# Kernel optimization log

Measured on AMD Instinct MI355X. Metric: run time of the kernel, lower is better.

The kernel has to match this reference:

```python
import jax, jax.numpy as jnp
from jax import lax

D_MODEL = 2048
BATCH = 4
SEQ = 4096
DEPTH = 4

GRID_W = 64
CTX_LEN = 256
N_MIXERS = 2
N_RET_LAYERS = (DEPTH + 1) // 2
N_MLA_LAYERS = DEPTH // 2

RET_HEADS = 8
RET_DK = D_MODEL // RET_HEADS
RET_DV = 2 * D_MODEL // RET_HEADS
RET_CHUNK = 128
RET_ROPE_BASE = 10000.0
GN_EPS = 1e-6

MLA_HEADS = 16
MLA_Q_LORA = 512
MLA_KV_LORA = 512
MLA_D_NOPE = 128
MLA_D_ROPE = 64
MLA_D_V = 128
MLA_Q_BLOCK = 128
MLA_SCALE = (MLA_D_NOPE + MLA_D_ROPE) ** -0.5
AXIAL_ROPE_BASE = 10000.0
RMS_EPS = 1e-6

FFN_HIDDEN = (((8 * D_MODEL + 2) // 3) + 255) // 256 * 256

DEEPNORM_ALPHA = (2 * DEPTH) ** 0.25
DEEPNORM_BETA = (8 * DEPTH) ** -0.25
LN_EPS = 1e-5


def layer_norm(x, g, b):
    xf = x.astype(jnp.float32)
    mu = jnp.mean(xf, axis=-1, keepdims=True)
    var = jnp.mean(jnp.square(xf - mu), axis=-1, keepdims=True)
    return ((xf - mu) * lax.rsqrt(var + LN_EPS) * g + b).astype(x.dtype)


def rms_norm(x, g):
    xf = x.astype(jnp.float32)
    return (xf * lax.rsqrt(jnp.mean(jnp.square(xf), axis=-1, keepdims=True) + RMS_EPS) * g).astype(x.dtype)


def rope_tables(pos, inv_freq):
    ang = pos.astype(jnp.float32)[:, None] * inv_freq[None, :]
    return jnp.cos(ang), jnp.sin(ang)


def apply_rope(x, cos, sin):
    x1, x2 = jnp.split(x, 2, axis=-1)
    c = cos[:, None, :]
    s = sin[:, None, :]
    return jnp.concatenate([x1 * c - x2 * s, x1 * s + x2 * c], axis=-1).astype(x.dtype)


def apply_rope_2d(x, row_cos, row_sin, col_cos, col_sin):
    xr, xc = jnp.split(x, 2, axis=-1)
    return jnp.concatenate([apply_rope(xr, row_cos, row_sin), apply_rope(xc, col_cos, col_sin)], axis=-1)


def modulation(cond, w, b):
    return jnp.split(jax.nn.silu(cond) @ w + b, 6, axis=-1)


def retention_chunkwise(q, k, v, log_gamma, s0):
    B, H, N, dk = q.shape
    dv = v.shape[-1]
    C = RET_CHUNK
    nc = N // C

    def to_chunks(t):
        return t.reshape(B, H, nc, C, t.shape[-1]).transpose(2, 0, 1, 3, 4)

    idx = jnp.arange(C, dtype=jnp.float32)
    diff = idx[:, None] - idx[None, :]
    intra = jnp.where(diff >= 0, jnp.exp(log_gamma[:, None, None] * jnp.maximum(diff, 0.0)), 0.0)
    q_dec = jnp.exp(log_gamma[:, None] * (idx + 1.0))[:, :, None]
    k_dec = jnp.exp(log_gamma[:, None] * (C - 1.0 - idx))[:, :, None]
    c_dec = jnp.exp(log_gamma * C)[:, None, None]

    def step(S, qkv):
        qc, kc, vc = qkv
        scores = jnp.einsum('bhid,bhjd->bhij', qc, kc) * intra
        o = jnp.einsum('bhij,bhjv->bhiv', scores, vc) + jnp.einsum('bhid,bhdv->bhiv', qc * q_dec, S)
        S = S * c_dec + jnp.einsum('bhjd,bhjv->bhdv', kc * k_dec, vc)
        return S, o

    S, o = lax.scan(step, s0, (to_chunks(q), to_chunks(k), to_chunks(v)))
    return o.transpose(1, 2, 0, 3, 4).reshape(B, H, N, dv), S


def head_group_norm(o):
    mu = jnp.mean(o, axis=-1, keepdims=True)
    var = jnp.mean(jnp.square(o - mu), axis=-1, keepdims=True)
    o = (o - mu) * lax.rsqrt(var + GN_EPS)
    B, H, N, dv = o.shape
    return o.transpose(0, 2, 1, 3).reshape(B, N, H * dv)


def retention_mixer(u_x, u_c, ret_cos, ret_sin, w_qkv, w_g, decay_logit, w_o, ctx_out):
    H, dk, dv = RET_HEADS, RET_DK, RET_DV

    def project(u):
        B, N, _ = u.shape
        q, k, v = jnp.split(u @ w_qkv, [H * dk, 2 * H * dk], axis=-1)
        return q.reshape(B, N, H, dk), k.reshape(B, N, H, dk) * (dk ** -0.5), v.reshape(B, N, H, dv)

    def heads_first(t):
        return t.astype(jnp.float32).transpose(0, 2, 1, 3)

    q_x, k_x, v_x = project(u_x)
    q_x = apply_rope(q_x, ret_cos, ret_sin)
    k_x = apply_rope(k_x, ret_cos, ret_sin)
    q_x, k_x, v_x = heads_first(q_x), heads_first(k_x), heads_first(v_x)
    q_c, k_c, v_c = project(u_c)
    q_c, k_c, v_c = heads_first(q_c), heads_first(k_c), heads_first(v_c)

    log_gamma = jax.nn.log_sigmoid(decay_logit.astype(jnp.float32))
    s0 = jnp.zeros((q_x.shape[0], H, dk, dv), jnp.float32)
    flip = lambda t: jnp.flip(t, axis=2)
    oc_f, sc_f = retention_chunkwise(q_c, k_c, v_c, log_gamma[0], s0)
    ox_f, _ = retention_chunkwise(q_x, k_x, v_x, log_gamma[0], sc_f)
    oc_b, sc_b = retention_chunkwise(flip(q_c), flip(k_c), flip(v_c), log_gamma[1], s0)
    ox_b, _ = retention_chunkwise(flip(q_x), flip(k_x), flip(v_x), log_gamma[1], sc_b)

    def combine(u, o_f, o_b):
        g_f, g_b = jnp.split(u @ w_g, 2, axis=-1)
        y = (jax.nn.silu(g_f) * head_group_norm(o_f).astype(u.dtype)
             + jax.nn.silu(g_b) * head_group_norm(o_b).astype(u.dtype))
        return y @ w_o

    y_x = combine(u_x, ox_f, flip(ox_b))
    y_c = combine(u_c, oc_f, flip(oc_b)) if ctx_out else None
    return y_x, y_c


def mla_attend(qn, qr, kn, kr, v):
    s = jnp.einsum('bqhd,bkhd->bhqk', qn, kn) + jnp.einsum('bqhd,bkd->bhqk', qr, kr)
    p = jax.nn.softmax(s.astype(jnp.float32) * MLA_SCALE, axis=-1)
    return jnp.einsum('bhqk,bkhd->bqhd', p.astype(v.dtype), v)


def mla_block_attention(qn, qr, kn, kr, v):
    B, N, H, _ = qn.shape
    nb = N // MLA_Q_BLOCK

    def blocks(t):
        return t.reshape(B, nb, MLA_Q_BLOCK, *t.shape[2:]).swapaxes(0, 1)

    o = lax.map(lambda qs: mla_attend(qs[0], qs[1], kn, kr, v), (blocks(qn), blocks(qr)))
    return o.swapaxes(0, 1).reshape(B, N, H, MLA_D_V)


def mla_mixer(u_x, u_c, row_cos, row_sin, col_cos, col_sin,
              w_dq, g_q, w_uq, w_dkv, g_kv, w_ukv, w_o, ctx_out):
    H, dn, dr, dv = MLA_HEADS, MLA_D_NOPE, MLA_D_ROPE, MLA_D_V

    def queries(u):
        B, N, _ = u.shape
        q = (rms_norm(u @ w_dq, g_q) @ w_uq).reshape(B, N, H, dn + dr)
        return q[..., :dn], q[..., dn:]

    def keys_values(u):
        B, N, _ = u.shape
        ckv = u @ w_dkv
        c_kv = rms_norm(ckv[..., :MLA_KV_LORA], g_kv)
        kr = ckv[..., MLA_KV_LORA:]
        kv = (c_kv @ w_ukv).reshape(B, N, H, dn + dv)
        return kv[..., :dn], kr, kv[..., dn:]

    qn_x, qr_x = queries(u_x)
    qr_x = apply_rope_2d(qr_x, row_cos, row_sin, col_cos, col_sin)
    kn_x, kr_x, v_x = keys_values(u_x)
    kr_x = apply_rope_2d(kr_x[:, :, None, :], row_cos, row_sin, col_cos, col_sin)[:, :, 0, :]
    kn_c, kr_c, v_c = keys_values(u_c)

    kn = jnp.concatenate([kn_x, kn_c], axis=1)
    kr = jnp.concatenate([kr_x, kr_c], axis=1)
    v = jnp.concatenate([v_x, v_c], axis=1)
    B, N, _ = u_x.shape
    o_x = mla_block_attention(qn_x, qr_x, kn, kr, v)
    y_x = o_x.reshape(B, N, H * dv) @ w_o
    y_c = None
    if ctx_out:
        qn_c, qr_c = queries(u_c)
        o_c = mla_attend(qn_c, qr_c, kn_c, kr_c, v_c)
        y_c = o_c.reshape(B, u_c.shape[1], H * dv) @ w_o
    return y_x, y_c


def swiglu(u, w_in, w_out):
    a, b = jnp.split(u @ w_in, 2, axis=-1)
    return (jax.nn.silu(a) * b) @ w_out


def setup_inputs(seed: int = 0) -> dict:
    key = jax.random.key(seed)
    ks = jax.random.split(key, 21)
    f32 = jnp.float32
    D, F = D_MODEL, FFN_HIDDEN

    def nrm(k, shape, scale):
        return jax.random.normal(k, shape, f32) * scale

    ret_qkv_w = 2 * RET_HEADS * RET_DK + RET_HEADS * RET_DV
    base_logit = jnp.log(2.0 ** (5.0 + jnp.arange(RET_HEADS, dtype=f32)) - 1.0)
    return {
        'x': nrm(ks[0], (BATCH, SEQ, D), 1.0),
        'c': nrm(ks[1], (BATCH, D), 1.0),
        'ctx': nrm(ks[2], (BATCH, CTX_LEN, D), 1.0),
        'c_ctx': nrm(ks[3], (D,), 1.0),
        'ada_w': nrm(ks[4], (DEPTH, D, 6 * D), 0.5 * D ** -0.5),
        'ada_b': nrm(ks[5], (DEPTH, 6 * D), 0.02),
        'ln_g': 1.0 + nrm(ks[6], (DEPTH, 2, D), 0.02),
        'ln_b': nrm(ks[7], (DEPTH, 2, D), 0.02),
        'ret_w_qkv': nrm(ks[8], (N_RET_LAYERS, D, ret_qkv_w), D ** -0.5),
        'ret_w_g': nrm(ks[9], (N_RET_LAYERS, D, 2 * RET_HEADS * RET_DV), D ** -0.5),
        'ret_decay_logit': base_logit + nrm(ks[10], (N_RET_LAYERS, 2, RET_HEADS), 0.1),
        'ret_w_o': nrm(ks[11], (N_RET_LAYERS, RET_HEADS * RET_DV, D), DEEPNORM_BETA * (RET_HEADS * RET_DV) ** -0.5),
        'mla_w_dq': nrm(ks[12], (N_MLA_LAYERS, D, MLA_Q_LORA), D ** -0.5),
        'mla_g_q': 1.0 + nrm(ks[13], (N_MLA_LAYERS, MLA_Q_LORA), 0.02),
        'mla_w_uq': nrm(ks[14], (N_MLA_LAYERS, MLA_Q_LORA, MLA_HEADS * (MLA_D_NOPE + MLA_D_ROPE)), MLA_Q_LORA ** -0.5),
        'mla_w_dkv': nrm(ks[15], (N_MLA_LAYERS, D, MLA_KV_LORA + MLA_D_ROPE), D ** -0.5),
        'mla_g_kv': 1.0 + nrm(ks[16], (N_MLA_LAYERS, MLA_KV_LORA), 0.02),
        'mla_w_ukv': nrm(ks[17], (N_MLA_LAYERS, MLA_KV_LORA, MLA_HEADS * (MLA_D_NOPE + MLA_D_V)), MLA_KV_LORA ** -0.5),
        'mla_w_o': nrm(ks[18], (N_MLA_LAYERS, MLA_HEADS * MLA_D_V, D), DEEPNORM_BETA * (MLA_HEADS * MLA_D_V) ** -0.5),
        'ffn_w_in': nrm(ks[19], (DEPTH, D, 2 * F), D ** -0.5),
        'ffn_w_out': nrm(ks[20], (DEPTH, F, D), DEEPNORM_BETA * F ** -0.5),
    }


def reference(x, c, ctx, c_ctx, ada_w, ada_b, ln_g, ln_b,
              ret_w_qkv, ret_w_g, ret_decay_logit, ret_w_o,
              mla_w_dq, mla_g_q, mla_w_uq, mla_w_dkv, mla_g_kv, mla_w_ukv, mla_w_o,
              ffn_w_in, ffn_w_out):
    N = x.shape[1]
    ROWS = N // GRID_W
    rows = jnp.repeat(jnp.arange(ROWS), GRID_W)
    cols = jnp.tile(jnp.arange(GRID_W), ROWS)
    t = jnp.arange(N)

    axial_dim = MLA_D_ROPE // 2
    axial_inv = AXIAL_ROPE_BASE ** (-jnp.arange(axial_dim // 2, dtype=jnp.float32) * 2.0 / axial_dim)
    row_cos, row_sin = rope_tables(rows, axial_inv)
    col_cos, col_sin = rope_tables(cols, axial_inv)
    ret_inv = RET_ROPE_BASE ** (-jnp.linspace(0.0, 1.0, RET_DK // 2, dtype=jnp.float32))
    ret_cos, ret_sin = rope_tables(t, ret_inv)

    h_x, h_c = x, ctx
    for i in range(DEPTH):
        ctx_out = i < DEPTH - 1
        sh_a, sc_a, g_a, sh_f, sc_f, g_f = [m[:, None, :] for m in modulation(c, ada_w[i], ada_b[i])]
        csh_a, csc_a, cg_a, csh_f, csc_f, cg_f = modulation(c_ctx, ada_w[i], ada_b[i])

        u_x = h_x * (1.0 + sc_a) + sh_a
        u_c = h_c * (1.0 + csc_a) + csh_a
        j = i // N_MIXERS
        if i % N_MIXERS == 0:
            y_x, y_c = retention_mixer(u_x, u_c, ret_cos, ret_sin, ret_w_qkv[j], ret_w_g[j],
                                       ret_decay_logit[j], ret_w_o[j], ctx_out)
# ... rest of the reference not shown
```

## Files before the change

### kernel.hip

```cpp
#include <hip/hip_runtime.h>
#include <cstdio>
#include <cstdint>
#define MK_LAUNCH_PER_PHASE 0
namespace pg8 {
#define PG8_LAS __attribute__((address_space(3)))
typedef unsigned short bf16_t;
typedef short bf16x8 __attribute__((ext_vector_type(8)));
typedef float f32x4 __attribute__((ext_vector_type(4)));
typedef unsigned u32x4 __attribute__((ext_vector_type(4)));
constexpr int BM = 256, BK = 64, HALF = 128, HTB = HALF * BK * 2  , STAGE_BYTES = 8 * HTB, NXCD = 8, WGM = 8;

__host__ __device__ __forceinline__ int lds_byte(int r, int c) { const int st = (r >> 4) * 2 + (c >> 5), rr = r & 15, cc = c & 31, ob = rr * 64 + cc * 2; return st * 1024 + (ob ^ (((ob >> 9) & 1) << 5)); }
__host__ __device__ __forceinline__ void stage_rc(int b, int& R, int& C) { const int st = b / 1024, sb = b % 1024, swz = sb ^ (((sb >> 9) & 1) << 5); R = (st >> 1) * 16 + swz / 64; C = (st & 1) * 32 + (swz % 64) / 2; }
__host__ __device__ __forceinline__ int perm32(int rho) { const int n = rho >> 4, i = rho & 15; return 8 * (i >> 2) + 4 * n + (i & 3); }

struct Unit { int pm, pn, k0, nt, ks; };
struct Gemm { const bf16_t* A; const bf16_t* Bt; int M, N, K; };

struct StaticOrder {
    int nM, nN, nwg, G, c;
    __host__ __device__ void init(int M, int N, int G_, int c_) { nM = M / BM; nN = N / BM; nwg = nM * nN; G = G_; c = c_; }
    __host__ __device__ bool next(int i, Unit& u) const {
        const long L = (long)i * G + c; if (L >= nwg) return false;
        int wgid = (int)L; { const int q = nwg / NXCD, r = nwg % NXCD, xcd = wgid % NXCD, off = wgid / NXCD; wgid = (xcd < r ? xcd * (q + 1) : r * (q + 1) + (xcd - r) * q) + off; }
// ... 464 lines not shown
                    if (rope) { const f32x4* cp = (const f32x4*)(acs + ((size_t)t * 32 + p0) * 2); const f32x4 c0 = cp[0], c1 = cp[1];
                        v0 = (f32x4){v0[0] * c0[0] - v0[1] * c0[1], v0[0] * c0[1] + v0[1] * c0[0], v0[2] * c0[2] - v0[3] * c0[3], v0[2] * c0[3] + v0[3] * c0[2]};
                        v1 = (f32x4){v1[0] * c1[0] - v1[1] * c1[1], v1[0] * c1[1] + v1[1] * c1[0], v1[2] * c1[2] - v1[3] * c1[3], v1[2] * c1[3] + v1[3] * c1[2]}; }
                    v4u w; w.x = cvt_pk_bf16(v0[0], v0[1]); w.y = cvt_pk_bf16(v0[2], v0[3]); w.z = cvt_pk_bf16(v1[0], v1[1]); w.w = cvt_pk_bf16(v1[2], v1[3]);
                    *(v4u*)(QB + (size_t)r * 3072 + col) = w; } }
    }
};

__device__ __forceinline__ int srccol(int mode, int n, int halfn) {
    if (mode == 1) { if (n >= 4096) return n; const int d = n & 255; return (n & ~255) + ((d & 1) ? 128 + (d >> 1) : (d >> 1)); }
    if (mode == 2) { const int t = n >> 8, r = n & 255; return (r < 128) ? t * 128 + r : halfn + t * 128 + (r - 128); }
    if (mode == 4) { const int h = n / 192, d = n - h * 192; if (d < 128) return n; const int p = d - 128, hf = p >> 5, dd = p & 31; return h * 192 + 128 + hf * 32 + ((dd & 1) ? 16 + (dd >> 1) : (dd >> 1)); }
    if (mode == 5) { const int hf = n >> 5, dd = n & 31; return 512 + hf * 32 + ((dd & 1) ? 16 + (dd >> 1) : (dd >> 1)); }
    return n;
}
struct CvtJob { const float* W; bf16* WT; int ldw, K, Nd, mode, halfn; const float* kscale; };
template <bool KS> __device__ __forceinline__ void transpose_item(const CvtJob& J, LAS float* scr, int item, int lane) {
    const int nblk = J.Nd / 32, kb = item / nblk, nb = item - kb * nblk, k0 = 64 * kb, n0 = 32 * nb;
    const int sc = srccol(J.mode, n0 + (lane & 31), J.halfn);
#pragma unroll
    for (int i = 0; i < 32; ++i) { const int kk = 2 * i + (lane >> 5); float w = J.W[(size_t)(k0 + kk) * J.ldw + sc]; if (KS) w *= J.kscale[k0 + kk]; scr[kk * 33 + (lane & 31)] = w; }
    LDS_WAIT(); asm volatile("" ::: "memory");
    const int c = lane & 7;
#pragma unroll
    for (int j = 0; j < 4; ++j) { const int n = (lane >> 3) + 8 * j; const LAS float* s = scr + (8 * c) * 33 + n;
        v4u o; o.x = cvt_pk_bf16(s[0 * 33], s[1 * 33]); o.y = cvt_pk_bf16(s[2 * 33], s[3 * 33]); o.z = cvt_pk_bf16(s[4 * 33], s[5 * 33]); o.w = cvt_pk_bf16(s[6 * 33], s[7 * 33]);
        *(v4u*)(J.WT + (size_t)(n0 + n) * J.K + k0 + 8 * c) = o; }
    LDS_WAIT(); asm volatile("" ::: "memory");
}

struct Args { const float* in[21]; float* out; unsigned char* ws; int ph_lo, ph_hi; };
enum { I_X = 0, I_C, I_CTX, I_CCTX, I_ADAW, I_ADAB, I_LNG, I_LNB, I_RWQKV, I_RWG, I_RDEC, I_RWO, I_MWDQ, I_MGQ, I_MWUQ, I_MWDKV, I_MGKV, I_MWUKV, I_MWO, I_FWIN, I_FWOUT };

__device__ __forceinline__ CvtJob cvt_job(const Args& a, int j) {
    unsigned char* ws = a.ws; CvtJob J; J.mode = 0; J.halfn = 0; J.kscale = nullptr;
    if (j < 6) { const int l = j / 3, k = j - 3 * l;
        if (k == 0) { J.W = a.in[I_RWQKV] + (size_t)l * 2048 * 8192; J.WT = (bf16*)(ws + WS_WQKV) + (size_t)l * 8192 * 2048; J.ldw = 8192; J.K = 2048; J.Nd = 8192; J.mode = 1; }
        else if (k == 1) { J.W = a.in[I_RWG] + (size_t)l * 2048 * 8192; J.WT = (bf16*)(ws + WS_WG) + (size_t)l * 8192 * 2048; J.ldw = 8192; J.K = 2048; J.Nd = 8192; J.mode = 2; J.halfn = 4096; }
        else { J.W = a.in[I_RWO] + (size_t)l * 4096 * 2048; J.WT = (bf16*)(ws + WS_WOR) + (size_t)l * 2048 * 4096; J.ldw = 2048; J.K = 4096; J.Nd = 2048; }
    } else if (j < 18) { const int jj = j - 6, l = jj / 6, k = jj - 6 * l; bf16* wd = (bf16*)(ws + WS_WD) + (size_t)l * 1280 * 2048;
        if (k == 0) { J.W = a.in[I_MWDQ] + (size_t)l * 2048 * 512; J.WT = wd; J.ldw = 512; J.K = 2048; J.Nd = 512; }
        else if (k == 1) { J.W = a.in[I_MWDKV] + (size_t)l * 2048 * 576; J.WT = wd + (size_t)512 * 2048; J.ldw = 576; J.K = 2048; J.Nd = 512; }
        else if (k == 2) { J.W = a.in[I_MWDKV] + (size_t)l * 2048 * 576; J.WT = wd + (size_t)1024 * 2048; J.ldw = 576; J.K = 2048; J.Nd = 64; J.mode = 5; }
        else if (k == 3) { J.W = a.in[I_MWUQ] + (size_t)l * 512 * 3072; J.WT = (bf16*)(ws + WS_WUQ) + (size_t)l * 3072 * 512; J.ldw = 3072; J.K = 512; J.Nd = 3072; J.mode = 4; J.kscale = a.in[I_MGQ] + (size_t)l * 512; }
        else if (k == 4) { J.W = a.in[I_MWUKV] + (size_t)l * 512 * 4096; J.WT = (bf16*)(ws + WS_WUKV) + (size_t)l * 4096 * 512; J.ldw = 4096; J.K = 512; J.Nd = 4096; J.kscale = a.in[I_MGKV] + (size_t)l * 512; }
        else { J.W = a.in[I_MWO] + (size_t)l * 2048 * 2048; J.WT = (bf16*)(ws + WS_WOM) + (size_t)l * 2048 * 2048; J.ldw = 2048; J.K = 2048; J.Nd = 2048; }
    } else { const int jj = j - 18, l = jj >> 1;
        if ((jj & 1) == 0) { J.W = a.in[I_FWIN] + (size_t)l * 2048 * 11264; J.WT = (bf16*)(ws + WS_WIN) + (size_t)l * 11264 * 2048; J.ldw = 11264; J.K = 2048; J.Nd = 11264; J.mode = 2; J.halfn = 5632; }
        else { J.W = a.in[I_FWOUT] + (size_t)l * 5632 * 2048; J.WT = (bf16*)(ws + WS_WOUT) + (size_t)l * 2048 * 5632; J.ldw = 2048; J.K = 5632; J.Nd = 2048; }
    }
    return J;
}
constexpr int N_CVT_JOBS = 26;
__host__ __device__ constexpr bool cvt_deferred(int j) { return (j >= 3 && j < 6) || (j >= 12 && j < 18) || (j >= 22); }
constexpr int N_DEF_ITEMS = 2 * 8192 + 4096 + (512 + 512 + 64 + 768 + 1024 + 2048) + 2 * (11264 + 5632);

__device__ __forceinline__ bool def_resolve(const Args& a, int idx, CvtJob& J, int& it) {
    if (idx >= N_DEF_ITEMS) return false;
    int cum = 0;
    for (int j = 0; j < N_CVT_JOBS; ++j) { if (!cvt_deferred(j)) continue; const CvtJob Jj = cvt_job(a, j); const int nit = (Jj.K / 64) * (Jj.Nd / 32);
        if (idx < cum + nit) { J = Jj; it = idx - cum; return true; }
        cum += nit; }
    return false;
}
__device__ __forceinline__ void convert_deferred(const Args& a, LAS float* scr, int lane, int first, int stride, int cnt) {
    for (int k0 = 0; k0 < cnt; k0 += 4) {
        CvtJob J[4]; int it[4]; bool ok[4]; float r[4][32];
#pragma unroll
        for (int q = 0; q < 4; ++q) { ok[q] = def_resolve(a, first + (k0 + q) * stride, J[q], it[q]);
            if (ok[q]) { const int nblk = J[q].Nd / 32, kb = it[q] / nblk, nb = it[q] - kb * nblk, kk0 = 64 * kb, n0 = 32 * nb; const int sc = srccol(J[q].mode, n0 + (lane & 31), J[q].halfn);
                const float* wp = J[q].W + (size_t)(kk0 + (lane >> 5)) * J[q].ldw + sc;
#pragma unroll
                for (int i = 0; i < 32; ++i) r[q][i] = wp[(size_t)(2 * i) * J[q].ldw]; } }
#pragma unroll
        for (int q = 0; q < 4; ++q) { if (!ok[q]) continue;
            const int nblk = J[q].Nd / 32, kb = it[q] / nblk, nb = it[q] - kb * nblk, kk0 = 64 * kb, n0 = 32 * nb;
#pragma unroll
            for (int i = 0; i < 32; ++i) { const int kk = 2 * i + (lane >> 5); float w = r[q][i]; if (J[q].kscale) w *= J[q].kscale[kk0 + kk]; scr[kk * 33 + (lane & 31)] = w; }
            LDS_WAIT(); asm volatile("" ::: "memory");
            const int c = lane & 7;
#pragma unroll
            for (int j = 0; j < 4; ++j) { const int n = (lane >> 3) + 8 * j; const LAS float* s = scr + (8 * c) * 33 + n;
                v4u o; o.x = cvt_pk_bf16(s[0 * 33], s[1 * 33]); o.y = cvt_pk_bf16(s[2 * 33], s[3 * 33]); o.z = cvt_pk_bf16(s[4 * 33], s[5 * 33]); o.w = cvt_pk_bf16(s[6 * 33], s[7 * 33]);
                *(v4u*)(J[q].WT + (size_t)(n0 + n) * J[q].K + kk0 + 8 * c) = o; }
            LDS_WAIT(); asm volatile("" ::: "memory"); }
    }
}
__device__ __forceinline__ void phase_pro_a(const Args& a, LAS unsigned char* lds, int tid, int lane, int wave, int vcu, int G) {
    unsigned char* ws = a.ws;
    const int gw = vcu * NWAVES + wave, NGW = G * NWAVES;
#ifndef PROA_REP_CVT
#define PROA_REP_CVT 1
#endif
#ifndef PROA_REP_GEMV
#define PROA_REP_GEMV 1
#endif
    for (int rep_c = 0; rep_c < PROA_REP_CVT; ++rep_c)
    { LAS float* scr = (LAS float*)(lds + wave * 16384);
      int cum = 0;
      for (int j = 0; j < N_CVT_JOBS; ++j) { if (cvt_deferred(j)) continue; const CvtJob J = cvt_job(a, j); const int nit = (J.K / 64) * (J.Nd / 32);
          int start = (gw - cum) % NGW; if (start < 0) start += NGW;
          if (J.kscale) { for (int it = start; it < nit; it += NGW) transpose_item<true>(J, scr, it, lane); }
          else { for (int it = start; it < nit; it += NGW) transpose_item<false>(J, scr, it, lane); }
          cum = (cum + nit) % NGW; }
      const int gt = vcu * 512 + tid, NT = G * 512;
      for (int l = 0; l < 2; ++l) { v4u* z = (v4u*)((bf16*)(ws + WS_WD) + (size_t)l * 1280 * 2048 + (size_t)1088 * 2048);
          for (int i = gt; i < 192 * 2048 / 8; i += NT) z[i] = (v4u){0u, 0u, 0u, 0u}; }
    }
    __syncthreads();
    { const int gt = vcu * 512 + tid, NT = G * 512; f32x2* rcs = (f32x2*)(ws + WS_RCS); f32x2* acs = (f32x2*)(ws + WS_ACS);
      for (int e = gt; e < 4096 * 128; e += NT) { const int t = e >> 7, j = e & 127; const float inv = exp2f(-((float)j * (1.0f / 127.0f)) * 13.287712379549449f);
          const float ang = (float)t * inv; rcs[e] = (f32x2){cosf(ang), sinf(ang)}; }
      for (int e = gt; e < 4096 * 32; e += NT) { const int t = e >> 5, p = e & 31; const int j = p & 15; const float inv = exp2f(-((float)j * (1.0f / 16.0f)) * 13.287712379549449f);
          const float pos = (p < 16) ? (float)(t >> 6) : (float)(t & 63); const float ang = pos * inv; acs[e] = (f32x2){cosf(ang), sinf(ang)}; }
    }
    { LAS float* sc = (LAS float*)lds;
      LAS float* red = (LAS float*)(lds + 5 * 2048 * 4);
      for (int i = tid; i < 5 * 2048; i += 512) { const float v = (i < 4 * 2048) ? a.in[I_C][i] : a.in[I_CCTX][i - 4 * 2048]; sc[i] = silu_f(v); }
      __syncthreads();
      float* mod = (float*)(ws + WS_MOD);
      const int kq = lane >> 4, c4 = lane & 15;
      for (int rep_g = 0; rep_g < PROA_REP_GEMV; ++rep_g)
      for (int it = vcu; it < 4 * 192; it += G) { const int layer = it / 192, col0 = (it - layer * 192) * 64;
          const float* Wl = a.in[I_ADAW] + (size_t)layer * 2048 * 12288 + col0 + 4 * c4;
          float acc[5][4];
#pragma unroll
          for (int r = 0; r < 5; ++r)
#pragma unroll
              for (int e = 0; e < 4; ++e) acc[r][e] = 0.f;
#pragma unroll 8
          for (int j = 0; j < 64; ++j) { const int k = wave * 256 + 4 * j + kq; const f32x4 w = *(const f32x4*)(Wl + (size_t)k * 12288);
#pragma unroll
              for (int r = 0; r < 5; ++r) { const float s = sc[r * 2048 + k]; acc[r][0] += s * w[0]; acc[r][1] += s * w[1]; acc[r][2] += s * w[2]; acc[r][3] += s * w[3]; } }
#pragma unroll
          for (int r = 0; r < 5; ++r)
#pragma unroll
              for (int e = 0; e < 4; ++e) { float v = acc[r][e]; v += shx(v, 16, lane); v += shx(v, 32, lane); acc[r][e] = v; }
          if (lane < 16) {
// ... 440 lines not shown
  for (int r = 0; r < 16; ++r) { const int orow = crow(r, hi);
#pragma unroll
    for (int d0 = 0; d0 < 4; ++d0) Ow[(size_t)orow * LDO + d0 * 32 + r32] = (bf16)(cvt_pk_bf16(o[d0][r] * rli[r], 0.f) & 0xffffu); }
  __syncthreads();
#undef SLOAD
#undef SWRITE
#undef RESC
}
}

__device__ __forceinline__ void phase_attn(const Args& a, bool withctx, LAS unsigned char* lds, int tid, int vcu, int G) {
    const bf16* QB = (const bf16*)(a.ws + WS_QB); const bf16* KN = (const bf16*)(a.ws + WS_KN); const bf16* KR = (const bf16*)(a.ws + WS_KR); const bf16* VB = (const bf16*)(a.ws + WS_VB);
    bf16* AO = (bf16*)(a.ws + WS_AO);
    const int nunits = 1024 + (withctx ? 64 : 0);
    for (int u = vcu; u < nunits; u += G) {
        int b, h, qrow0, krow0, seq;
        if (u < 1024) { const int bh = u >> 4, qb = u & 15; b = bh >> 4; h = bh & 15; qrow0 = b * TPB + qb * 256; krow0 = b * TPB; seq = TPB; }
        else { const int v = u - 1024; b = v >> 4; h = v & 15; qrow0 = b * TPB + SEQ; krow0 = b * TPB + SEQ; seq = CTXL; }
        att::attn_body(QB + (size_t)qrow0 * 3072 + h * 192, KN + (size_t)krow0 * 2048 + h * 128, KR + (size_t)krow0 * 64, VB + (size_t)krow0 * 2048 + h * 128,
                       AO + (size_t)qrow0 * 2048 + h * 128, seq, lds, tid);
    }
}

constexpr int PH_PER_LAYER = 10, PH_TOTAL = 2 + DEPTH * PH_PER_LAYER;
#ifndef MK_LAUNCH_PER_PHASE
#define MK_LAUNCH_PER_PHASE 0
#endif

__global__ void __launch_bounds__(NWAVES * 64, 2) fwd(Args a) {
    extern __shared__ __attribute__((aligned(16))) unsigned char lds_raw[];
    LAS unsigned char* lds = (LAS unsigned char*)lds_raw;
    const int tid = threadIdx.x, lane = tid & 63, wave = __builtin_amdgcn_readfirstlane(tid >> 6);
    const int G = gridDim.x; const int bx = blockIdx.x; const int vcu = (G % 8 == 0) ? (bx % 8) * (G / 8) + bx / 8 : bx;
    volatile LAS unsigned* MISC = (volatile LAS unsigned*)(lds + MISC_OFF);
    for (int u = tid; u < (LDS_BYTES - LDSCTL_OFF) / 4; u += NWAVES * 64) ((LAS unsigned*)(lds + LDSCTL_OFF))[u] = 0u;
    __syncthreads();
    const int lo = a.ph_lo, hi = a.ph_hi; const bool use_bar = (hi - lo) > 1;
    XcdBarrier bar; bar.bar = (unsigned*)(a.ws + WS_CTL) + CW_BAR; bar.x = 0; bar.st = MISC + 8;
    if (use_bar) bar = xcd_barrier_post((unsigned*)(a.ws + WS_CTL) + CW_BAR, MISC + 8);
#ifndef DBLMASK
#define DBLMASK 0u
#endif
#define REP(k) (((DBLMASK >> (k)) & 1) ? 2 : 1)
#ifndef PHMASK
#define PHMASK 0xFFFFFFFFu
#endif
#define IN(k) (lo <= (k) && (k) < hi)
#define SEAM(k) do { if ((k) + 1 < hi) xcd_barrier(bar, wave); } while (0)
#define U ((const bf16*)(ws + WS_U))
#define Y ((bf16*)(ws + WS_Y))
#define FRESH_TID() int lane_l; asm volatile("v_mbcnt_lo_u32_b32 %0, -1, 0\n\tv_mbcnt_hi_u32_b32 %0, -1, %0" : "=v"(lane_l));     const int wave_l = wave, tid_l = (wave << 6) | lane_l; (void)tid_l; (void)wave_l; size_t wz_ = 0; asm volatile("" : "+s"(wz_)); Args al = a; al.ws = a.ws + wz_; unsigned char* ws = al.ws; (void)ws;     int bxl = bx, vcul = vcu; asm volatile("" : "+s"(bxl), "+s"(vcul)); (void)bxl; (void)vcul

#define TAIL(cur_, fi_, cnt_) do { if (G == 256 && bxl >= (fi_)) convert_deferred(al, (LAS float*)(lds + wave_l * 16384), lane_l, (cur_) + (bxl - (fi_)) * NWAVES + wave_l, (G - (fi_)) * NWAVES, (cnt_)); } while (0)
    constexpr int TS_QKV = 0, TS_GATE = TS_QKV + 128 * 8 * 8, TS_WIN0 = TS_GATE + 128 * 8 * 8, TS_WOUT0 = TS_WIN0 + 80 * 8 * 12, TS_DQKV = TS_WOUT0 + 128 * 8 * 8, TS_WIN1 = TS_DQKV + 172 * 8 * 12, TS_WOUT1 = TS_WIN1 + 80 * 8 * 12, TS_END = TS_WOUT1 + 128 * 8 * 8;

    if (((PHMASK >> 0) & 1) && IN(0)) { for (int rep = 0; rep < REP(0); ++rep) { FRESH_TID(); phase_pro_a(al, lds, tid_l, lane_l, wave_l, vcul, G); __syncthreads(); } SEAM(0); }
    if (((PHMASK >> 1) & 1) && IN(1)) { FRESH_TID(); phase_pro_b(al, lane_l, wave_l, vcul, G); SEAM(1); }

    for (int layer = 0; layer < DEPTH; ++layer) {
        const int pb = 2 + layer * PH_PER_LAYER; const int j = layer >> 1; const bool last = (layer == DEPTH - 1);
        if ((layer & 1) == 0) {
            if (((PHMASK >> 2) & 1) && IN(pb + 0)) { FRESH_TID();
                pg8::Gemm g{U, (const bf16*)(ws + WS_WQKV) + (size_t)j * 8192 * 2048, M, 8192, 2048}; pg8::TileOrder S; S.init(NTM, 32, G, bxl, 0, 0, 32);
                EpiQKV E{(bf16*)(ws + WS_RQ), (bf16*)(ws + WS_RK), (bf16*)(ws + WS_RV), (const float*)(ws + WS_RCS)};
                for (int rep = 0; rep < REP(2); ++rep) { pg8::gemm_phase<EpiQKV, pg8::TileOrder, true, true>(lds, g, S, E, tid_l); __syncthreads(); } if (layer == 0) TAIL(TS_QKV, 128, 8); SEAM(pb + 0); }
            if (((PHMASK >> 3) & 1) && IN(pb + 1)) { for (int rep = 0; rep < REP(3); ++rep) { FRESH_TID(); phase_ret_scan(al, j, lds, tid_l, lane_l, wave_l, vcul, G); __syncthreads(); } SEAM(pb + 1); }
            if (((PHMASK >> 4) & 1) && IN(pb + 2)) { FRESH_TID();
                pg8::Gemm g{U, (const bf16*)(ws + WS_WG) + (size_t)j * 8192 * 2048, M, 8192, 2048}; pg8::TileOrder S; S.init(NTM, 32, G, bxl, 0, 0, 32);
                EpiGate E{(const bf16*)(ws + WS_OF), (const bf16*)(ws + WS_OB), (const float*)(ws + WS_PART), (bf16*)(ws + WS_YG)};
                for (int rep = 0; rep < REP(4); ++rep) { pg8::gemm_phase<EpiGate, pg8::TileOrder, true, true>(lds, g, S, E, tid_l); __syncthreads(); } if (layer == 0) TAIL(TS_GATE, 128, 8); SEAM(pb + 2); }
            if (((PHMASK >> 5) & 1) && IN(pb + 3)) { FRESH_TID();
                pg8::Gemm g{(const bf16*)(ws + WS_YG), (const bf16*)(ws + WS_WOR) + (size_t)j * 2048 * 4096, M, 2048, 4096}; pg8::TileOrder S; S.init(NTL, 8, G, bxl, 1, KSPLIT, 64);
                EpiBf E{Y, Y, 2048, 0, (float*)(ws + WS_YP)};
                for (int rep = 0; rep < REP(5); ++rep) { pg8::gemm_phase<EpiBf, pg8::TileOrder, true, true>(lds, g, S, E, tid_l); __syncthreads(); } SEAM(pb + 3); }
        } else {
            if (((PHMASK >> 6) & 1) && IN(pb + 0)) { FRESH_TID();
                pg8::Gemm g{U, (const bf16*)(ws + WS_WD) + (size_t)j * 1280 * 2048, M, 1280, 2048}; pg8::TileOrder S; S.init(NTM, 5, G, bxl, 0, 0, 32);
                EpiDQKV E{(bf16*)(ws + WS_CQN), (bf16*)(ws + WS_CKVN), (bf16*)(ws + WS_KR), (float*)(ws + WS_SSQ), (const float*)(ws + WS_ACS)};
                for (int rep = 0; rep < REP(6); ++rep) { pg8::gemm_phase<EpiDQKV, pg8::TileOrder, true, true>(lds, g, S, E, tid_l); __syncthreads(); } if (layer == 1) TAIL(TS_DQKV, 84, 12); SEAM(pb + 0); }
            if (((PHMASK >> 8) & 1) && IN(pb + 2)) { FRESH_TID();
                { pg8::Gemm g{(const bf16*)(ws + WS_CQN), (const bf16*)(ws + WS_WUQ) + (size_t)j * 3072 * 512, M, 3072, 512}; pg8::TileOrder S; S.init(last ? NTL : NTM, 12, G, bxl, last ? 1 : 0, 0, 8);
                  EpiUQ E{(bf16*)(ws + WS_QB), (const float*)(ws + WS_ACS), (const float*)(ws + WS_SSQ)};
                  for (int rep = 0; rep < REP(8); ++rep) { pg8::gemm_phase<EpiUQ, pg8::TileOrder, true, true>(lds, g, S, E, tid_l); __syncthreads(); } }
                __syncthreads();
                { pg8::Gemm g{(const bf16*)(ws + WS_CKVN), (const bf16*)(ws + WS_WUKV) + (size_t)j * 4096 * 512, M, 4096, 512}; pg8::TileOrder S; S.init(NTM, 16, G, bxl, 0, 0, 8);
                  EpiUKV E{(bf16*)(ws + WS_KN), (bf16*)(ws + WS_VB), (const float*)(ws + WS_SSQ)};
                  for (int rep = 0; rep < REP(8); ++rep) { pg8::gemm_phase<EpiUKV, pg8::TileOrder, true, true>(lds, g, S, E, tid_l); __syncthreads(); } }
                SEAM(pb + 2); }
            if (((PHMASK >> 9) & 1) && IN(pb + 3)) { FRESH_TID(); for (int rep = 0; rep < REP(9); ++rep) phase_attn(al, !last, lds, tid_l, vcul, G); SEAM(pb + 3); }
            if (((PHMASK >> 10) & 1) && IN(pb + 4)) { FRESH_TID();
                pg8::Gemm g{(const bf16*)(ws + WS_AO), (const bf16*)(ws + WS_WOM) + (size_t)j * 2048 * 2048, M, 2048, 2048}; pg8::TileOrder S; S.init(NTL, 8, G, bxl, 1, last ? 0 : KSPLIT, 32);
                EpiBf E{Y, Y, 2048, 0, (float*)(ws + WS_YP)};
                for (int rep = 0; rep < REP(10); ++rep) { pg8::gemm_phase<EpiBf, pg8::TileOrder, true, true>(lds, g, S, E, tid_l); __syncthreads(); } SEAM(pb + 4); }
        }
        if (((PHMASK >> 11) & 1) && IN(pb + 5)) { if (REP(11) > 1) { FRESH_TID(); phase_ln(al, layer, 0, lds, tid_l, lane_l, wave_l, vcul, G, true); } FRESH_TID(); phase_ln(al, layer, 0, lds, tid_l, lane_l, wave_l, vcul, G); SEAM(pb + 5); }
        if (((PHMASK >> 12) & 1) && IN(pb + 6)) { FRESH_TID();
            pg8::Gemm g{U, (const bf16*)(ws + WS_WIN) + (size_t)layer * 11264 * 2048, M, 11264, 2048}; pg8::TileOrder S; S.init(last ? NTL : NTM, 44, G, bxl, last ? 1 : 0, 0, 32);
            EpiSwiglu E{(bf16*)(ws + WS_HID)};
#if defined(SPLIT_WIN_PROBE)
            { pg8::TileOrder S1 = S; S1.ilim = 6; pg8::gemm_phase<EpiSwiglu, pg8::TileOrder, true, true>(lds, g, S1, E, tid_l); __syncthreads(); xcd_barrier(bar, wave);
              pg8::TileOrder S2 = S; S2.ioff = 6; pg8::gemm_phase<EpiSwiglu, pg8::TileOrder, true, true>(lds, g, S2, E, tid_l); __syncthreads(); } SEAM(pb + 6); }
#else
            for (int rep = 0; rep < REP(12); ++rep) { pg8::gemm_phase<EpiSwiglu, pg8::TileOrder, true, true>(lds, g, S, E, tid_l); __syncthreads(); } if (layer < 2) TAIL(layer == 0 ? TS_WIN0 : TS_WIN1, 176, 12); SEAM(pb + 6); }
#endif
        if (((PHMASK >> 13) & 1) && IN(pb + 7)) { FRESH_TID();
            pg8::Gemm g{(const bf16*)(ws + WS_HID), (const bf16*)(ws + WS_WOUT) + (size_t)layer * 2048 * 5632, M, 2048, 5632}; pg8::TileOrder S; S.init(NTL, 8, G, bxl, 1, last ? 0 : KSPLIT, 88);
            EpiBf E{Y, Y, 2048, 0, (float*)(ws + WS_YP)};
            for (int rep = 0; rep < REP(13); ++rep) { pg8::gemm_phase<EpiBf, pg8::TileOrder, true, true>(lds, g, S, E, tid_l); __syncthreads(); } if (layer < 2) TAIL(layer == 0 ? TS_WOUT0 : TS_WOUT1, 128, 8); SEAM(pb + 7); }
        if (((PHMASK >> 14) & 1) && IN(pb + 8) && layer == 1) { FRESH_TID();
            const int c0 = (G == 256) ? TS_END : 0; if (c0 < N_DEF_ITEMS) { const int NGW = G * NWAVES; convert_deferred(al, (LAS float*)(lds + wave_l * 16384), lane_l, c0 + vcul * NWAVES + wave_l, NGW, ((N_DEF_ITEMS - c0 + NGW - 1) / NGW + 3) & ~3); } __syncthreads(); }
        if (((PHMASK >> 14) & 1) && IN(pb + 8)) { if (REP(11) > 1) { FRESH_TID(); phase_ln(al, layer, 1, lds, tid_l, lane_l, wave_l, vcul, G, true); } FRESH_TID(); phase_ln(al, layer, 1, lds, tid_l, lane_l, wave_l, vcul, G); SEAM(pb + 8); }
    }
#undef IN
#undef SEAM
#undef U
#undef Y
}

extern "C" void kernel_launch(void* const* d_in, const int* in_sizes, int n_in, void* d_out, int out_size, void* d_ws, size_t ws_size, hipStream_t stream) {
    static int grid = 0;
    if (grid == 0) {
        if (n_in != 21 || ws_size < WS_END) { fprintf(stderr, "kernel_launch: need 21 inputs and %zu bytes of workspace; got %d, %zu\n", (size_t)WS_END, n_in, ws_size); grid = -1; return; }
        int dev = 0, cus = 0, per_cu = 0;
        if (hipGetDevice(&dev) != hipSuccess || hipDeviceGetAttribute(&cus, hipDeviceAttributeMultiprocessorCount, dev) != hipSuccess) { grid = -1; return; }
        if (hipFuncSetAttribute((const void*)fwd, hipFuncAttributeMaxDynamicSharedMemorySize, LDS_BYTES) != hipSuccess) { fprintf(stderr, "kernel_launch: hipFuncSetAttribute failed\n"); grid = -1; return; }
        if (hipOccupancyMaxActiveBlocksPerMultiprocessor(&per_cu, (const void*)fwd, NWAVES * 64, LDS_BYTES) != hipSuccess || per_cu < 1)
            fprintf(stderr, "kernel_launch: occupancy query reports %d workgroups per CU\n", per_cu);
        (void)hipGetLastError();
        grid = cus;
    }
    if (grid < 0) return;
    if (hipMemsetAsync((char*)d_ws + WS_CTL, 0, CTL_ZERO_BYTES, stream) != hipSuccess) return;
    Args a{};
    for (int i = 0; i < 21; ++i) a.in[i] = (const float*)d_in[i];
    a.out = (float*)d_out; a.ws = (unsigned char*)d_ws;
#if MK_LAUNCH_PER_PHASE
    for (int p = 0; p < PH_TOTAL; ++p) {
        const int pl = (p - 2) % PH_PER_LAYER, layer = (p - 2) / PH_PER_LAYER;
        if (p >= 2 && (pl == 9 || (pl == 4 && (layer & 1) == 0))) continue;
        a.ph_lo = p; a.ph_hi = p + 1;
        hipLaunchKernelGGL(fwd, dim3(grid), dim3(NWAVES * 64), LDS_BYTES, stream, a);
    }
#else
    a.ph_lo = 0; a.ph_hi = PH_TOTAL;
    hipLaunchKernelGGL(fwd, dim3(grid), dim3(NWAVES * 64), LDS_BYTES, stream, a);
#endif
    const hipError_t le = hipPeekAtLastError();
    if (le != hipSuccess) fprintf(stderr, "kernel_launch: launch failed: %s\n", hipGetErrorName(le));
}
```

Measured before the change: 10.33 ms.

## Defer more weight conversions into per-layer GEMM tail slots, ordered by layer need

More of the fp32-to-bf16 weight transposes move out of the prologue. Only the first-layer retention QKV and FFN jobs are still converted up front. The rest are reordered by the layer that first needs them and placed in idle tail workgroups of the GEMM phases in layers 0 through 2, with a static_assert checking that each layer's weights are ready in time. The deferred converter now batches up to four consecutive items from the same job and resolves the job once per batch instead of per item. The aim is to shorten the serial prologue by hiding conversion work in GEMM tails, at the cost of more scheduling complexity and possible contention with the GEMMs.

```diff
diff --git a/kernel.hip b/kernel.hip
--- a/kernel.hip
+++ b/kernel.hip
@@ -540,38 +540,47 @@
     return J;
 }
 constexpr int N_CVT_JOBS = 26;
-__host__ __device__ constexpr bool cvt_deferred(int j) { return (j >= 3 && j < 6) || (j >= 12 && j < 18) || (j >= 22); }
-constexpr int N_DEF_ITEMS = 2 * 8192 + 4096 + (512 + 512 + 64 + 768 + 1024 + 2048) + 2 * (11264 + 5632);
-
-__device__ __forceinline__ bool def_resolve(const Args& a, int idx, CvtJob& J, int& it) {
-    if (idx >= N_DEF_ITEMS) return false;
+__host__ __device__ constexpr bool cvt_deferred(int j) { return !(j < 3 || j == 18 || j == 19); }
+__host__ __device__ constexpr int def_job(int k) { return k < 6 ? 6 + k : k < 8 ? 20 + (k - 6) : k < 11 ? 3 + (k - 8) : k < 13 ? 22 + (k - 11) : k < 19 ? 12 + (k - 13) : 24 + (k - 19); }
+constexpr int N_DEF_JOBS = 21, DEF_MLA = 512 + 512 + 64 + 768 + 1024 + 2048, DEF_FFN = 11264 + 5632, DEF_RET = 2 * 8192 + 4096;
+constexpr int DEF_DL0 = DEF_MLA + DEF_FFN, DEF_DL1 = DEF_DL0 + DEF_RET + DEF_FFN, DEF_DL2 = DEF_DL1 + DEF_MLA + DEF_FFN;
+constexpr int N_DEF_ITEMS = DEF_DL2;
+
+__device__ __forceinline__ bool def_resolve(const Args& a, int idx, int lim, CvtJob& J, int& it) {
+    if (idx >= lim) return false;
     int cum = 0;
-    for (int j = 0; j < N_CVT_JOBS; ++j) { if (!cvt_deferred(j)) continue; const CvtJob Jj = cvt_job(a, j); const int nit = (Jj.K / 64) * (Jj.Nd / 32);
+    for (int k = 0; k < N_DEF_JOBS; ++k) { const CvtJob Jj = cvt_job(a, def_job(k)); const int nit = (Jj.K / 64) * (Jj.Nd / 32);
         if (idx < cum + nit) { J = Jj; it = idx - cum; return true; }
         cum += nit; }
     return false;
 }
-__device__ __forceinline__ void convert_deferred(const Args& a, LAS float* scr, int lane, int first, int stride, int cnt) {
+__device__ __forceinline__ void convert_deferred(const Args& a, LAS float* scr, int lane, int first, int stride, int cnt, int lim = N_DEF_ITEMS) {
     for (int k0 = 0; k0 < cnt; k0 += 4) {
-        CvtJob J[4]; int it[4]; bool ok[4]; float r[4][32];
-#pragma unroll
-        for (int q = 0; q < 4; ++q) { ok[q] = def_resolve(a, first + (k0 + q) * stride, J[q], it[q]);
-            if (ok[q]) { const int nblk = J[q].Nd / 32, kb = it[q] / nblk, nb = it[q] - kb * nblk, kk0 = 64 * kb, n0 = 32 * nb; const int sc = srccol(J[q].mode, n0 + (lane & 31), J[q].halfn);
-                const float* wp = J[q].W + (size_t)(kk0 + (lane >> 5)) * J[q].ldw + sc;
-#pragma unroll
-                for (int i = 0; i < 32; ++i) r[q][i] = wp[(size_t)(2 * i) * J[q].ldw]; } }
-#pragma unroll
-        for (int q = 0; q < 4; ++q) { if (!ok[q]) continue;
-            const int nblk = J[q].Nd / 32, kb = it[q] / nblk, nb = it[q] - kb * nblk, kk0 = 64 * kb, n0 = 32 * nb;
-#pragma unroll
-            for (int i = 0; i < 32; ++i) { const int kk = 2 * i + (lane >> 5); float w = r[q][i]; if (J[q].kscale) w *= J[q].kscale[kk0 + kk]; scr[kk * 33 + (lane & 31)] = w; }
-            LDS_WAIT(); asm volatile("" ::: "memory");
-            const int c = lane & 7;
-#pragma unroll
-            for (int j = 0; j < 4; ++j) { const int n = (lane >> 3) + 8 * j; const LAS float* s = scr + (8 * c) * 33 + n;
-                v4u o; o.x = cvt_pk_bf16(s[0 * 33], s[1 * 33]); o.y = cvt_pk_bf16(s[2 * 33], s[3 * 33]); o.z = cvt_pk_bf16(s[4 * 33], s[5 * 33]); o.w = cvt_pk_bf16(s[6 * 33], s[7 * 33]);
-                *(v4u*)(J[q].WT + (size_t)(n0 + n) * J[q].K + kk0 + 8 * c) = o; }
-            LDS_WAIT(); asm volatile("" ::: "memory"); }
+        int q0 = 0;
+        while (q0 < 4) {
+            CvtJob J; int it0; const int idx0 = first + (k0 + q0) * stride;
+            if (!def_resolve(a, idx0, lim, J, it0)) return;
+            const int nblk = J.Nd / 32, nit = (J.K / 64) * nblk;
+            int m = 1; while (q0 + m < 4 && it0 + m * stride < nit && idx0 + m * stride < lim) ++m;
+            float r[4][32];
+#pragma unroll
+            for (int x = 0; x < 4; ++x) if (x < m) { const int it = it0 + x * stride, kb = it / nblk, nb = it - kb * nblk, kk0 = 64 * kb, n0 = 32 * nb; const int sc = srccol(J.mode, n0 + (lane & 31), J.halfn);
+                const float* wp = J.W + (size_t)(kk0 + (lane >> 5)) * J.ldw + sc;
+#pragma unroll
+                for (int i = 0; i < 32; ++i) r[x][i] = wp[(size_t)(2 * i) * J.ldw]; }
+#pragma unroll
+            for (int x = 0; x < 4; ++x) if (x < m) { const int it = it0 + x * stride, kb = it / nblk, nb = it - kb * nblk, kk0 = 64 * kb, n0 = 32 * nb;
+#pragma unroll
+                for (int i = 0; i < 32; ++i) { const int kk = 2 * i + (lane >> 5); float w = r[x][i]; if (J.kscale) w *= J.kscale[kk0 + kk]; scr[kk * 33 + (lane & 31)] = w; }
+                LDS_WAIT(); asm volatile("" ::: "memory");
+                const int c = lane & 7;
+#pragma unroll
+                for (int j = 0; j < 4; ++j) { const int n = (lane >> 3) + 8 * j; const LAS float* s = scr + (8 * c) * 33 + n;
+                    v4u o; o.x = cvt_pk_bf16(s[0 * 33], s[1 * 33]); o.y = cvt_pk_bf16(s[2 * 33], s[3 * 33]); o.z = cvt_pk_bf16(s[4 * 33], s[5 * 33]); o.w = cvt_pk_bf16(s[6 * 33], s[7 * 33]);
+                    *(v4u*)(J.WT + (size_t)(n0 + n) * J.K + kk0 + 8 * c) = o; }
+                LDS_WAIT(); asm volatile("" ::: "memory"); }
+            q0 += m;
+        }
     }
 }
 __device__ __forceinline__ void phase_pro_a(const Args& a, LAS unsigned char* lds, int tid, int lane, int wave, int vcu, int G) {
@@ -1118,7 +1127,11 @@
 #define FRESH_TID() int lane_l; asm volatile("v_mbcnt_lo_u32_b32 %0, -1, 0\n\tv_mbcnt_hi_u32_b32 %0, -1, %0" : "=v"(lane_l));     const int wave_l = wave, tid_l = (wave << 6) | lane_l; (void)tid_l; (void)wave_l; size_t wz_ = 0; asm volatile("" : "+s"(wz_)); Args al = a; al.ws = a.ws + wz_; unsigned char* ws = al.ws; (void)ws;     int bxl = bx, vcul = vcu; asm volatile("" : "+s"(bxl), "+s"(vcul)); (void)bxl; (void)vcul
 
 #define TAIL(cur_, fi_, cnt_) do { if (G == 256 && bxl >= (fi_)) convert_deferred(al, (LAS float*)(lds + wave_l * 16384), lane_l, (cur_) + (bxl - (fi_)) * NWAVES + wave_l, (G - (fi_)) * NWAVES, (cnt_)); } while (0)
-    constexpr int TS_QKV = 0, TS_GATE = TS_QKV + 128 * 8 * 8, TS_WIN0 = TS_GATE + 128 * 8 * 8, TS_WOUT0 = TS_WIN0 + 80 * 8 * 12, TS_DQKV = TS_WOUT0 + 128 * 8 * 8, TS_WIN1 = TS_DQKV + 172 * 8 * 12, TS_WOUT1 = TS_WIN1 + 80 * 8 * 12, TS_END = TS_WOUT1 + 128 * 8 * 8;
+    constexpr int TC_A = 8, TC_WIN = 12, TC_WOUT = 8, TC_DQKV = 12;
+    constexpr int SZ_A = 128 * 8 * TC_A, SZ_WIN = 80 * 8 * TC_WIN, SZ_WOUT = 128 * 8 * TC_WOUT, SZ_DQKV = 172 * 8 * TC_DQKV;
+    constexpr int TS_QKV0 = 0, TS_GATE0 = TS_QKV0 + SZ_A, TS_WIN0 = TS_GATE0 + SZ_A, TS_WOUT0 = TS_WIN0 + SZ_WIN, TS_DQKV = TS_WOUT0 + SZ_WOUT, TS_WIN1 = TS_DQKV + SZ_DQKV, TS_WOUT1 = TS_WIN1 + SZ_WIN,
+                  TS_QKV2 = TS_WOUT1 + SZ_WOUT, TS_GATE2 = TS_QKV2 + SZ_A, TS_WIN2 = TS_GATE2 + SZ_A, TS_WOUT2 = TS_WIN2 + SZ_WIN, TS_END = TS_WOUT2 + SZ_WOUT;
+    static_assert(TS_DQKV >= DEF_DL0 && TS_QKV2 >= DEF_DL1 && TS_END >= DEF_DL2, "the tail slots of layers 0 / 0-1 / 0-2 must cover what layers 1 / 2 / 3 need");
 
     if (((PHMASK >> 0) & 1) && IN(0)) { for (int rep = 0; rep < REP(0); ++rep) { FRESH_TID(); phase_pro_a(al, lds, tid_l, lane_l, wave_l, vcul, G); __syncthreads(); } SEAM(0); }
     if (((PHMASK >> 1) & 1) && IN(1)) { FRESH_TID(); phase_pro_b(al, lane_l, wave_l, vcul, G); SEAM(1); }
@@ -1129,12 +1142,12 @@
             if (((PHMASK >> 2) & 1) && IN(pb + 0)) { FRESH_TID();
                 pg8::Gemm g{U, (const bf16*)(ws + WS_WQKV) + (size_t)j * 8192 * 2048, M, 8192, 2048}; pg8::TileOrder S; S.init(NTM, 32, G, bxl, 0, 0, 32);
                 EpiQKV E{(bf16*)(ws + WS_RQ), (bf16*)(ws + WS_RK), (bf16*)(ws + WS_RV), (const float*)(ws + WS_RCS)};
-                for (int rep = 0; rep < REP(2); ++rep) { pg8::gemm_phase<EpiQKV, pg8::TileOrder, true, true>(lds, g, S, E, tid_l); __syncthreads(); } if (layer == 0) TAIL(TS_QKV, 128, 8); SEAM(pb + 0); }
+                for (int rep = 0; rep < REP(2); ++rep) { pg8::gemm_phase<EpiQKV, pg8::TileOrder, true, true>(lds, g, S, E, tid_l); __syncthreads(); } if (layer == 0) TAIL(TS_QKV0, 128, TC_A); else TAIL(TS_QKV2, 128, TC_A); SEAM(pb + 0); }
             if (((PHMASK >> 3) & 1) && IN(pb + 1)) { for (int rep = 0; rep < REP(3); ++rep) { FRESH_TID(); phase_ret_scan(al, j, lds, tid_l, lane_l, wave_l, vcul, G); __syncthreads(); } SEAM(pb + 1); }
             if (((PHMASK >> 4) & 1) && IN(pb + 2)) { FRESH_TID();
                 pg8::Gemm g{U, (const bf16*)(ws + WS_WG) + (size_t)j * 8192 * 2048, M, 8192, 2048}; pg8::TileOrder S; S.init(NTM, 32, G, bxl, 0, 0, 32);
                 EpiGate E{(const bf16*)(ws + WS_OF), (const bf16*)(ws + WS_OB), (const float*)(ws + WS_PART), (bf16*)(ws + WS_YG)};
-                for (int rep = 0; rep < REP(4); ++rep) { pg8::gemm_phase<EpiGate, pg8::TileOrder, true, true>(lds, g, S, E, tid_l); __syncthreads(); } if (layer == 0) TAIL(TS_GATE, 128, 8); SEAM(pb + 2); }
+                for (int rep = 0; rep < REP(4); ++rep) { pg8::gemm_phase<EpiGate, pg8::TileOrder, true, true>(lds, g, S, E, tid_l); __syncthreads(); } if (layer == 0) TAIL(TS_GATE0, 128, TC_A); else TAIL(TS_GATE2, 128, TC_A); SEAM(pb + 2); }
             if (((PHMASK >> 5) & 1) && IN(pb + 3)) { FRESH_TID();
                 pg8::Gemm g{(const bf16*)(ws + WS_YG), (const bf16*)(ws + WS_WOR) + (size_t)j * 2048 * 4096, M, 2048, 4096}; pg8::TileOrder S; S.init(NTL, 8, G, bxl, 1, KSPLIT, 64);
                 EpiBf E{Y, Y, 2048, 0, (float*)(ws + WS_YP)};
@@ -1143,7 +1156,7 @@
             if (((PHMASK >> 6) & 1) && IN(pb + 0)) { FRESH_TID();
                 pg8::Gemm g{U, (const bf16*)(ws + WS_WD) + (size_t)j * 1280 * 2048, M, 1280, 2048}; pg8::TileOrder S; S.init(NTM, 5, G, bxl, 0, 0, 32);
                 EpiDQKV E{(bf16*)(ws + WS_CQN), (bf16*)(ws + WS_CKVN), (bf16*)(ws + WS_KR), (float*)(ws + WS_SSQ), (const float*)(ws + WS_ACS)};
-                for (int rep = 0; rep < REP(6); ++rep) { pg8::gemm_phase<EpiDQKV, pg8::TileOrder, true, true>(lds, g, S, E, tid_l); __syncthreads(); } if (layer == 1) TAIL(TS_DQKV, 84, 12); SEAM(pb + 0); }
+                for (int rep = 0; rep < REP(6); ++rep) { pg8::gemm_phase<EpiDQKV, pg8::TileOrder, true, true>(lds, g, S, E, tid_l); __syncthreads(); } if (layer == 1) TAIL(TS_DQKV, 84, TC_DQKV); SEAM(pb + 0); }
             if (((PHMASK >> 8) & 1) && IN(pb + 2)) { FRESH_TID();
                 { pg8::Gemm g{(const bf16*)(ws + WS_CQN), (const bf16*)(ws + WS_WUQ) + (size_t)j * 3072 * 512, M, 3072, 512}; pg8::TileOrder S; S.init(last ? NTL : NTM, 12, G, bxl, last ? 1 : 0, 0, 8);
                   EpiUQ E{(bf16*)(ws + WS_QB), (const float*)(ws + WS_ACS), (const float*)(ws + WS_SSQ)};
@@ -1167,14 +1180,15 @@
             { pg8::TileOrder S1 = S; S1.ilim = 6; pg8::gemm_phase<EpiSwiglu, pg8::TileOrder, true, true>(lds, g, S1, E, tid_l); __syncthreads(); xcd_barrier(bar, wave);
               pg8::TileOrder S2 = S; S2.ioff = 6; pg8::gemm_phase<EpiSwiglu, pg8::TileOrder, true, true>(lds, g, S2, E, tid_l); __syncthreads(); } SEAM(pb + 6); }
 #else
-            for (int rep = 0; rep < REP(12); ++rep) { pg8::gemm_phase<EpiSwiglu, pg8::TileOrder, true, true>(lds, g, S, E, tid_l); __syncthreads(); } if (layer < 2) TAIL(layer == 0 ? TS_WIN0 : TS_WIN1, 176, 12); SEAM(pb + 6); }
+            for (int rep = 0; rep < REP(12); ++rep) { pg8::gemm_phase<EpiSwiglu, pg8::TileOrder, true, true>(lds, g, S, E, tid_l); __syncthreads(); } if (layer < 3) TAIL(layer == 0 ? TS_WIN0 : layer == 1 ? TS_WIN1 : TS_WIN2, 176, TC_WIN); SEAM(pb + 6); }
 #endif
         if (((PHMASK >> 13) & 1) && IN(pb + 7)) { FRESH_TID();
             pg8::Gemm g{(const bf16*)(ws + WS_HID), (const bf16*)(ws + WS_WOUT) + (size_t)layer * 2048 * 5632, M, 2048, 5632}; pg8::TileOrder S; S.init(NTL, 8, G, bxl, 1, last ? 0 : KSPLIT, 88);
             EpiBf E{Y, Y, 2048, 0, (float*)(ws + WS_YP)};
-            for (int rep = 0; rep < REP(13); ++rep) { pg8::gemm_phase<EpiBf, pg8::TileOrder, true, true>(lds, g, S, E, tid_l); __syncthreads(); } if (layer < 2) TAIL(layer == 0 ? TS_WOUT0 : TS_WOUT1, 128, 8); SEAM(pb + 7); }
-        if (((PHMASK >> 14) & 1) && IN(pb + 8) && layer == 1) { FRESH_TID();
-            const int c0 = (G == 256) ? TS_END : 0; if (c0 < N_DEF_ITEMS) { const int NGW = G * NWAVES; convert_deferred(al, (LAS float*)(lds + wave_l * 16384), lane_l, c0 + vcul * NWAVES + wave_l, NGW, ((N_DEF_ITEMS - c0 + NGW - 1) / NGW + 3) & ~3); } __syncthreads(); }
+            for (int rep = 0; rep < REP(13); ++rep) { pg8::gemm_phase<EpiBf, pg8::TileOrder, true, true>(lds, g, S, E, tid_l); __syncthreads(); } if (layer < 3) TAIL(layer == 0 ? TS_WOUT0 : layer == 1 ? TS_WOUT1 : TS_WOUT2, 128, TC_WOUT); SEAM(pb + 7); }
+        if (((PHMASK >> 14) & 1) && IN(pb + 8) && layer < 3 && G != 256) { FRESH_TID();
+            const int c0 = layer == 0 ? 0 : layer == 1 ? DEF_DL0 : DEF_DL1, c1 = layer == 0 ? DEF_DL0 : layer == 1 ? DEF_DL1 : DEF_DL2; const int NGW = G * NWAVES;
+            convert_deferred(al, (LAS float*)(lds + wave_l * 16384), lane_l, c0 + vcul * NWAVES + wave_l, NGW, ((c1 - c0 + NGW - 1) / NGW + 3) & ~3, c1); __syncthreads(); }
         if (((PHMASK >> 14) & 1) && IN(pb + 8)) { if (REP(11) > 1) { FRESH_TID(); phase_ln(al, layer, 1, lds, tid_l, lane_l, wave_l, vcul, G, true); } FRESH_TID(); phase_ln(al, layer, 1, lds, tid_l, lane_l, wave_l, vcul, G); SEAM(pb + 8); }
     }
 #undef IN
```

Measured after the change: 10.32 ms. Within noise of the previous version (-0.1%).
